# Kernel tuning notes

Measured on AMD Instinct MI355X. Metric: run time of the kernel, lower is better.

Reference implementation:

```python
import jax, jax.numpy as jnp
from jax import lax
import numpy as np

D_MODEL = 1024
BATCH = 32
SEQ = 2048
DEPTH = 2

CHUNK = 64
N_BRANCH = 4
D_MIX = 512
LRU_BLOCKS = 8
LRU_BLOCK = D_MIX // LRU_BLOCKS
LRU_CONV = 4
LRU_C = 8.0
SCONV_WIDTH = 3
RWKV_HEAD = 64
RWKV_HEADS = D_MIX // RWKV_HEAD
DECAY_LORA = 64
ICLR_LORA = 64
GATE_LORA = 128
GN_EPS = RWKV_HEAD * 1e-5
ATT_HEAD = 64
ATT_HEADS = D_MIX // ATT_HEAD
LEFT_CHUNKS = 8
BAND = (LEFT_CHUNKS + 1) * CHUNK
REL_CLIP = 128
NEG_INF = -1e30
D_FF = 4 * D_MODEL
D_PLE = 256
ALPHA = (2 * DEPTH) ** 0.25
BETA = (8 * DEPTH) ** -0.25
LN_EPS = 1e-5
COLS_A = 2 * D_MIX
COLS_B = 3 * D_MIX
COLS_C = 3 * D_MIX + DECAY_LORA + ICLR_LORA + GATE_LORA
COLS_D = 3 * D_MIX
IN_COLS = COLS_A + COLS_B + COLS_C + COLS_D
IN_SPLITS = (COLS_A, COLS_A + COLS_B, COLS_A + COLS_B + COLS_C)
RWKV_SPLITS = (D_MIX, 2 * D_MIX, 3 * D_MIX, 3 * D_MIX + DECAY_LORA, 3 * D_MIX + DECAY_LORA + ICLR_LORA)


def layer_norm(x, g, b):
    xf = x.astype(jnp.float32)
    mu = xf.mean(-1, keepdims=True)
    var = jnp.square(xf - mu).mean(-1, keepdims=True)
    return ((xf - mu) * lax.rsqrt(var + LN_EPS) * g + b).astype(x.dtype)


def causal_dwconv(x, w):
    k_width, chans = w.shape
    return lax.conv_general_dilated(x, w[:, None, :], window_strides=(1,), padding=[(k_width - 1, 0)],
                                    dimension_numbers=('NWC', 'WIO', 'NWC'), feature_group_count=chans)


def token_shift(z):
    return jnp.pad(z, ((0, 0), (1, 0), (0, 0)))[:, :-1]


def _linear_combine(left, right):
    a_l, b_l = left
    a_r, b_r = right
    return a_l * a_r, a_r * b_l + b_r


def rglru_branch(xa, ya, conv_w, conv_b, wr, br, wi, bi, lam):
    bsz, seq, _ = xa.shape
    xc = causal_dwconv(xa, conv_w) + conv_b
    xg = xc.reshape(bsz, seq, LRU_BLOCKS, LRU_BLOCK)
    r = jax.nn.sigmoid(jnp.einsum('bsgi,gij->bsgj', xg, wr).reshape(bsz, seq, D_MIX) + br)
    i = jax.nn.sigmoid(jnp.einsum('bsgi,gij->bsgj', xg, wi).reshape(bsz, seq, D_MIX) + bi)
    log_a = -LRU_C * r.astype(jnp.float32) * jax.nn.softplus(-lam.astype(jnp.float32))
    a = jnp.exp(log_a)
    u = (i * xc).astype(jnp.float32) * jnp.sqrt(-jnp.expm1(2.0 * log_a))
    _, h = lax.associative_scan(_linear_combine, (a, u), axis=1)
    return h.astype(xa.dtype) * jax.nn.gelu(ya, approximate=True)


def short_conv_branch(b_gate, c_gate, xh, conv_w):
    return b_gate * causal_dwconv(c_gate * xh, conv_w)


def rwkv7_branch(z, mu, w0, w2, a0, a2, g2, k_k, k_a, r_k, gn_g, gn_b):
    bsz, seq, _ = z.shape
    f32 = jnp.float32
    z = z + (token_shift(z) - z) * mu
    r, k, v, wd, ad, gd = jnp.split(z, RWKV_SPLITS, axis=-1)
    w_log = -jax.nn.softplus(-(w0 + jnp.tanh(wd) @ w2).astype(f32)) - 0.5
    decay = jnp.exp(-jnp.exp(w_log))
    a = jax.nn.sigmoid(a0 + ad @ a2)
    g = jax.nn.sigmoid(gd) @ g2

    def heads(t):
        return t.astype(f32).reshape(bsz, seq, RWKV_HEADS, RWKV_HEAD)

    kk = heads(k * k_k)
    kk = kk / jnp.maximum(jnp.sqrt(jnp.sum(kk * kk, axis=-1, keepdims=True)), 1e-12)
    k = heads(k * (1.0 + (a - 1.0) * k_a))
    r, v, a, decay = heads(r), heads(v), heads(a), heads(decay)

    def time_major(t):
        return jnp.moveaxis(t, 1, 0)

    def step(state, inp):
        r_t, w_t, k_t, v_t, a_t, b_t = inp
        sa = jnp.einsum('bhvk,bhk->bhv', state, a_t)
        state = (state * w_t[:, :, None, :] + sa[..., None] * b_t[:, :, None, :]
                 + v_t[..., None] * k_t[:, :, None, :])
        return state, jnp.einsum('bhvk,bhk->bhv', state, r_t)

    state0 = jnp.zeros((bsz, RWKV_HEADS, RWKV_HEAD, RWKV_HEAD), f32)
    _, o = lax.scan(step, state0, (time_major(r), time_major(decay), time_major(k), time_major(v),
                                   time_major(-kk), time_major(kk * a)))
    o = jnp.moveaxis(o, 0, 1)
    mean = o.mean(-1, keepdims=True)
    var = jnp.square(o - mean).mean(-1, keepdims=True)
    o = ((o - mean) * lax.rsqrt(var + GN_EPS) * gn_g.reshape(RWKV_HEADS, RWKV_HEAD)
         + gn_b.reshape(RWKV_HEADS, RWKV_HEAD))
    o = o + jnp.sum(r * k * r_k, axis=-1, keepdims=True) * v
    return (o.reshape(bsz, seq, D_MIX) * g).astype(z.dtype)


def chunk_attention(q, k, v, rel_bias):
    bsz, seq, _ = q.shape
    n_chunks = seq // CHUNK

    def heads(t):
        return t.reshape(bsz, seq, ATT_HEADS, ATT_HEAD).transpose(0, 2, 1, 3)

    q = heads(q) * (ATT_HEAD ** -0.5)
    pad = ((0, 0), (0, 0), (BAND - CHUNK, 0), (0, 0))
    k = jnp.pad(heads(k), pad)
    v = jnp.pad(heads(v), pad)
    rel = (BAND - CHUNK) + np.arange(CHUNK)[:, None] - np.arange(BAND)[None, :]
    bias = rel_bias[:, np.clip(rel, -REL_CLIP, REL_CLIP) + REL_CLIP].astype(jnp.float32)
    band_offsets = jnp.arange(BAND)

    def one_chunk(c):
        start = c * CHUNK
        qc = lax.dynamic_slice_in_dim(q, start, CHUNK, axis=2)
        kc = lax.dynamic_slice_in_dim(k, start, BAND, axis=2)
        vc = lax.dynamic_slice_in_dim(v, start, BAND, axis=2)
        s = jnp.einsum('bhqd,bhkd->bhqk', qc, kc).astype(jnp.float32) + bias
        valid = (start - (BAND - CHUNK) + band_offsets) >= 0
        s = jnp.where(valid, s, NEG_INF)
        pr = jax.nn.softmax(s, axis=-1).astype(vc.dtype)
        return jnp.einsum('bhqk,bhkd->bhqd', pr, vc)

    o = lax.map(one_chunk, jnp.arange(n_chunks))
    return o.transpose(1, 0, 3, 2, 4).reshape(bsz, seq, D_MIX)


def setup_inputs(seed: int = 0) -> dict:
    key = jax.random.key(seed)
    keys = iter(jax.random.split(key, 48))
    f32 = jnp.float32
    L = DEPTH

    def nrm(shape, scale):
        return jax.random.normal(next(keys), shape, f32) * scale

    x = nrm((BATCH, SEQ, D_MODEL), 1.0)
    p = nrm((DEPTH, BATCH, SEQ, D_PLE), 1.0)
    w_in = nrm((L, D_MODEL, IN_COLS), D_MODEL ** -0.5)
    lru_conv_w = nrm((L, LRU_CONV, D_MIX), LRU_CONV ** -0.5)
    lru_conv_b = nrm((L, D_MIX), 0.01)
    lru_wr = nrm((L, LRU_BLOCKS, LRU_BLOCK, LRU_BLOCK), LRU_BLOCK ** -0.5)
    lru_br = nrm((L, D_MIX), 0.01)
    lru_wi = nrm((L, LRU_BLOCKS, LRU_BLOCK, LRU_BLOCK), LRU_BLOCK ** -0.5)
    lru_bi = nrm((L, D_MIX), 0.01)
    a_pow = jax.random.uniform(next(keys), (L, D_MIX), f32, 0.9, 0.999)
    s_lam = a_pow ** (1.0 / LRU_C)
    lru_lambda = jnp.log(s_lam) - jnp.log1p(-s_lam)
    sconv_w = nrm((L, SCONV_WIDTH, D_MIX), SCONV_WIDTH ** -0.5)
    rwkv_mu = jax.random.uniform(next(keys), (L, COLS_C), f32)
    rwkv_w0 = jax.random.uniform(next(keys), (L, D_MIX), f32, -6.0, -1.0)
    rwkv_w2 = nrm((L, DECAY_LORA, D_MIX), 0.1)
    rwkv_a0 = nrm((L, D_MIX), 0.1)
    rwkv_a2 = nrm((L, ICLR_LORA, D_MIX), ICLR_LORA ** -0.5)
    rwkv_g2 = nrm((L, GATE_LORA, D_MIX), GATE_LORA ** -0.5)
    rwkv_k_k = 0.85 + nrm((L, D_MIX), 0.02)
    rwkv_k_a = 1.0 + nrm((L, D_MIX), 0.02)
    rwkv_r_k = nrm((L, RWKV_HEADS, RWKV_HEAD), 0.1)
    rwkv_gn_g = 1.0 + nrm((L, D_MIX), 0.02)
    rwkv_gn_b = nrm((L, D_MIX), 0.01)
    rel_bias = nrm((ATT_HEADS, 2 * REL_CLIP + 1), 0.5)
    w_branch = nrm((L, N_BRANCH, D_MIX, D_MODEL), D_MIX ** -0.5 * BETA)
    w_gate = nrm((L, N_BRANCH, D_MODEL, D_MODEL), D_MODEL ** -0.5)
    b_gate = nrm((L, N_BRANCH, D_MODEL), 0.01)
    w_out = nrm((L, D_MODEL, D_MODEL), D_MODEL ** -0.5 * BETA)
    ln1_g = 1.0 + nrm((L, D_MODEL), 0.02)
    ln1_b = nrm((L, D_MODEL), 0.01)
    w_ff1 = nrm((L, D_MODEL, D_FF), D_MODEL ** -0.5)
    w_ff2 = nrm((L, D_FF, D_MODEL), D_FF ** -0.5 * BETA)
    w_ple = nrm((L, D_PLE, D_MODEL), D_PLE ** -0.5)
    w_ple_gate = nrm((L, D_MODEL, D_MODEL), D_MODEL ** -0.5)
    b_ple_gate = nrm((L, D_MODEL), 0.01)
    ln2_g = 1.0 + nrm((L, D_MODEL), 0.02)
    ln2_b = nrm((L, D_MODEL), 0.01)
    return {'x': x, 'p': p, 'w_in': w_in,
            'lru_conv_w': lru_conv_w, 'lru_conv_b': lru_conv_b, 'lru_wr': lru_wr, 'lru_br': lru_br,
            'lru_wi': lru_wi, 'lru_bi': lru_bi, 'lru_lambda': lru_lambda,
            'sconv_w': sconv_w,
            'rwkv_mu': rwkv_mu, 'rwkv_w0': rwkv_w0, 'rwkv_w2': rwkv_w2, 'rwkv_a0': rwkv_a0,
            'rwkv_a2': rwkv_a2, 'rwkv_g2': rwkv_g2, 'rwkv_k_k': rwkv_k_k, 'rwkv_k_a': rwkv_k_a,
            'rwkv_r_k': rwkv_r_k, 'rwkv_gn_g': rwkv_gn_g, 'rwkv_gn_b': rwkv_gn_b,
            'rel_bias': rel_bias, 'w_branch': w_branch, 'w_gate': w_gate, 'b_gate': b_gate,
            'w_out': w_out, 'ln1_g': ln1_g, 'ln1_b': ln1_b, 'w_ff1': w_ff1, 'w_ff2': w_ff2,
            'w_ple': w_ple, 'w_ple_gate': w_ple_gate, 'b_ple_gate': b_ple_gate,
            'ln2_g': ln2_g, 'ln2_b': ln2_b}


def reference(x, p, w_in, lru_conv_w, lru_conv_b, lru_wr, lru_br, lru_wi, lru_bi, lru_lambda,
              sconv_w, rwkv_mu, rwkv_w0, rwkv_w2, rwkv_a0, rwkv_a2, rwkv_g2, rwkv_k_k, rwkv_k_a,
              rwkv_r_k, rwkv_gn_g, rwkv_gn_b, rel_bias, w_branch, w_gate, b_gate, w_out, ln1_g, ln1_b,
              w_ff1, w_ff2, w_ple, w_ple_gate, b_ple_gate, ln2_g, ln2_b):
    for l in range(DEPTH):
        h = x @ w_in[l]
        h_a, h_b, h_c, h_d = jnp.split(h, IN_SPLITS, axis=-1)
        xa, ya = jnp.split(h_a, 2, axis=-1)
        y_a = rglru_branch(xa, ya, lru_conv_w[l], lru_conv_b[l], lru_wr[l], lru_br[l],
                           lru_wi[l], lru_bi[l], lru_lambda[l])
        b_g, c_g, xh = jnp.split(h_b, 3, axis=-1)
        y_b = short_conv_branch(b_g, c_g, xh, sconv_w[l])
        y_c = rwkv7_branch(h_c, rwkv_mu[l], rwkv_w0[l], rwkv_w2[l], rwkv_a0[l], rwkv_a2[l], rwkv_g2[l],
                           rwkv_k_k[l], rwkv_k_a[l], rwkv_r_k[l], rwkv_gn_g[l], rwkv_gn_b[l])
        q, k, v = jnp.split(h_d, 3, axis=-1)
        y_d = chunk_attention(q, k, v, rel_bias)
        branches = (y_a, y_b, y_c, y_d)
        merged = jax.nn.sigmoid(x @ w_gate[l, 0] + b_gate[l, 0]) * (branches[0] @ w_branch[l, 0])
        for n in range(1, N_BRANCH):
            merged = merged + jax.nn.sigmoid(x @ w_gate[l, n] + b_gate[l, n]) * (branches[n] @ w_branch[l, n])
        x = layer_norm(ALPHA * x + merged @ w_out[l], ln1_g[l], ln1_b[l])
        ff = jnp.square(jax.nn.relu(x @ w_ff1[l])) @ w_ff2[l]
        ple = (p[l] @ w_ple[l]) * jax.nn.sigmoid(x @ w_ple_gate[l] + b_ple_gate[l])
        x = layer_norm(ALPHA * x + ff + ple, ln2_g[l], ln2_b[l])
    return x
```

## Files before the change

kernel.hip:

```cpp
#include <hip/hip_runtime.h>
#include <hip/hip_cooperative_groups.h>
#include <cstdio>
#include <cstdint>
namespace cg = cooperative_groups;

#ifndef REPK
#define REPK -1
#endif
#ifndef REPN
#define REPN 1
#endif
#ifndef REP_LRU
#define REP_LRU 1
#endif
#ifndef REP_RWKV
#define REP_RWKV 1
#endif
#ifndef REP_SV
#define REP_SV 1
#endif
#ifndef ONE_LAUNCH
#define ONE_LAUNCH 1
#endif

#define LAS __attribute__((address_space(3)))
typedef unsigned short bf16_t;
typedef short bf16x8 __attribute__((ext_vector_type(8)));
typedef short bf16x4 __attribute__((ext_vector_type(4)));
typedef float f32x4 __attribute__((ext_vector_type(4)));
typedef float f32x2 __attribute__((ext_vector_type(2)));
typedef unsigned u32x4 __attribute__((ext_vector_type(4)));
typedef unsigned u32x2 __attribute__((ext_vector_type(2)));

constexpr int D = 1024, BATCH = 32, SEQ = 2048, DEPTH = 2, MTOK = BATCH * SEQ;
constexpr int DMIX = 512, INC = 5888, DFF = 4096, DPLE = 256;
constexpr int COL_A = 0, COL_B = 1024, COL_C = 2560, COL_D = 4352;
constexpr float ALPHA = 1.4142135623730951f;
constexpr float LN_EPS = 1e-5f, GN_EPS = 64e-5f;

constexpr size_t MiB = 1ull << 20;
constexpr size_t WS_XB = 0, WS_WT = 128 * MiB, WS_PB = 180 * MiB, WS_H = 212 * MiB, WS_VT = 948 * MiB;
constexpr size_t WO_IN = 0, WO_G = 6029312, WO_B = WO_G + 4194304, WO_OUT4 = WO_B + 2097152, WO_FF1 = WO_OUT4 + 4194304,
                 WO_FF2 = WO_FF1 + 4194304, WO_PLE = WO_FF2 + 4194304, WO_PLEG = WO_PLE + 262144;
constexpr int LDS_BYTES = 131072 + 16 + 8256;
constexpr size_t WS_BAR = 1012 * MiB;

struct Params {
    const float* in[36];
    float* out;
    unsigned char* ws;
};

__device__ __forceinline__ float bf2f(unsigned v) { return __uint_as_float(v << 16); }
typedef __bf16 bf16x2_t __attribute__((ext_vector_type(2)));
__device__ __forceinline__ unsigned cvt_pk_bf16(float lo, float hi) { f32x2 v = {lo, hi}; bf16x2_t b = __builtin_convertvector(v, bf16x2_t); unsigned r; __builtin_memcpy(&r, &b, 4); return r; }
__device__ __forceinline__ bf16_t f2bf(float f) { return (bf16_t)(cvt_pk_bf16(f, 0.f) & 0xffffu); }
__device__ __forceinline__ float fexp(float x) { return __builtin_amdgcn_exp2f(x * 1.4426950408889634f); }
__device__ __forceinline__ float flog(float x) { return __builtin_amdgcn_logf(x) * 0.6931471805599453f; }
__device__ __forceinline__ float ftanh(float x) { return 1.0f - 2.0f * __builtin_amdgcn_rcpf(1.0f + fexp(2.0f * x)); }
__device__ __forceinline__ float flog1p_small(float x) { return flog(1.0f + x); }
__device__ __forceinline__ float fneg_expm1(float t) { return 1.0f - fexp(t); }
__device__ __forceinline__ float sigmoidf_(float x) { return __builtin_amdgcn_rcpf(1.0f + fexp(-x)); }
__device__ __forceinline__ float wave_sum(float v) {
    v += __int_as_float(__builtin_amdgcn_update_dpp(0, __float_as_int(v), 0xB1, 0xF, 0xF, true));
    v += __int_as_float(__builtin_amdgcn_update_dpp(0, __float_as_int(v), 0x4E, 0xF, 0xF, true));
    v += __int_as_float(__builtin_amdgcn_update_dpp(0, __float_as_int(v), 0x141, 0xF, 0xF, true));
    v += __int_as_float(__builtin_amdgcn_update_dpp(0, __float_as_int(v), 0x140, 0xF, 0xF, true));
    const float s0 = __int_as_float(__builtin_amdgcn_readlane(__float_as_int(v), 0)), s1 = __int_as_float(__builtin_amdgcn_readlane(__float_as_int(v), 16));
    const float s2 = __int_as_float(__builtin_amdgcn_readlane(__float_as_int(v), 32)), s3 = __int_as_float(__builtin_amdgcn_readlane(__float_as_int(v), 48));
    return (s0 + s1) + (s2 + s3);
}
template <int N> __device__ __forceinline__ void wave_sum_n(float (&v)[N]) {
#pragma unroll
    for (int i = 0; i < N; ++i) v[i] += __int_as_float(__builtin_amdgcn_update_dpp(0, __float_as_int(v[i]), 0xB1, 0xF, 0xF, true));
#pragma unroll
    for (int i = 0; i < N; ++i) v[i] += __int_as_float(__builtin_amdgcn_update_dpp(0, __float_as_int(v[i]), 0x4E, 0xF, 0xF, true));
#pragma unroll
    for (int i = 0; i < N; ++i) v[i] += __int_as_float(__builtin_amdgcn_update_dpp(0, __float_as_int(v[i]), 0x141, 0xF, 0xF, true));
#pragma unroll
    for (int i = 0; i < N; ++i) v[i] += __int_as_float(__builtin_amdgcn_update_dpp(0, __float_as_int(v[i]), 0x140, 0xF, 0xF, true));
#pragma unroll
    for (int i = 0; i < N; ++i) v[i] += __int_as_float(__builtin_amdgcn_update_dpp(0, __float_as_int(v[i]), 0x142, 0xA, 0xF, false));
#pragma unroll
    for (int i = 0; i < N; ++i) v[i] += __int_as_float(__builtin_amdgcn_update_dpp(0, __float_as_int(v[i]), 0x143, 0xC, 0xF, false));
#pragma unroll
    for (int i = 0; i < N; ++i) v[i] = __int_as_float(__builtin_amdgcn_readlane(__float_as_int(v[i]), 63));
}
__device__ __forceinline__ float shflx(float v, int lane, int m) { return __int_as_float(__builtin_amdgcn_ds_bpermute((lane ^ m) << 2, __float_as_int(v))); }
__device__ __forceinline__ void unpack8(u32x4 u, float* f) {
#pragma unroll
    for (int i = 0; i < 4; ++i) { f[2 * i] = __uint_as_float(u[i] << 16); f[2 * i + 1] = __uint_as_float(u[i] & 0xffff0000u); }
}
__device__ __forceinline__ u32x4 pack8(const float* f) {
    u32x4 u;
#pragma unroll
    for (int i = 0; i < 4; ++i) u[i] = cvt_pk_bf16(f[2 * i], f[2 * i + 1]);
    return u;
}

namespace pg8 {
constexpr int BM = 256, BK = 64, HALF = 128, HTB = HALF * BK * 2, STAGE_BYTES = 8 * HTB, NXCD = 8, WGM = 8;
__host__ __device__ __forceinline__ int lds_byte(int r, int c) { const int st = (r >> 4) * 2 + (c >> 5), rr = r & 15, cc = c & 31, ob = rr * 64 + cc * 2; return st * 1024 + (ob ^ (((ob >> 9) & 1) << 5)); }
__host__ __device__ __forceinline__ void stage_rc(int b, int& R, int& C) { const int st = b / 1024, sb = b % 1024, swz = sb ^ (((sb >> 9) & 1) << 5); R = (st >> 1) * 16 + swz / 64; C = (st & 1) * 32 + (swz % 64) / 2; }
__host__ __device__ __forceinline__ int perm32(int rho) { const int n = rho >> 4, i = rho & 15; return 8 * (i >> 2) + 4 * n + (i & 3); }
struct Unit { int pm, pn; };
struct Gemm { const bf16_t* A; const bf16_t* Bt; int M, N, K, lda, ldb; };
struct StaticOrder {
    int nM, nN, nwg, G, c, merge;
    __device__ void init(int M, int N, int G_, int c_, int merge_) { merge = merge_; nM = M / BM; nN = (merge_ ? N / 4 : N) / BM; nwg = nM * nN; G = G_; c = c_; }
    __device__ bool next(int i, Unit& u) const {
        int n = 0; if (merge) { n = i & 3; i >>= 2; }
        const long L = (long)i * G + c; if (L >= nwg) return false;
        int wgid = (int)L; { const int q = nwg / NXCD, r = nwg % NXCD, xcd = wgid % NXCD, off = wgid / NXCD; wgid = (xcd < r ? xcd * (q + 1) : r * (q + 1) + (xcd - r) * q) + off; }
        const int nig = WGM * nN, gid = wgid / nig, fm = gid * WGM, gsz = (nM - fm) < WGM ? (nM - fm) : WGM;
        u.pm = fm + ((wgid % nig) % gsz); u.pn = (wgid % nig) / gsz + n * nN; return true;
    }
};

struct Epi {
    int mode;
    int act;
    bf16_t* ob; int ldo;
    const float* bias;
    bf16_t* io2;
    const float* resf;
    const bf16_t* aux;
    __device__ __forceinline__ void operator()(const f32x4 (&acc)[2][2][4][2], const Unit& u, int wr, int wc, int fr, int fq, LAS unsigned char* dump) const {
        int row0 = u.pm * BM + wr * 64 + fr, col0 = u.pn * BM + wc * 32 + 8 * fq;
        asm volatile("" : "+v"(row0), "+v"(col0));
        float bv[2][8];
        if (mode == 1 || mode == 3) {
#pragma unroll
            for (int bj = 0; bj < 2; ++bj) { const f32x4 b0 = *(const f32x4*)(bias + col0 + bj * HALF), b1 = *(const f32x4*)(bias + col0 + bj * HALF + 4);
#pragma unroll
                for (int j = 0; j < 4; ++j) { bv[bj][j] = b0[j]; bv[bj][4 + j] = b1[j]; } }
        }
        if (mode != 0) {
#pragma unroll
            for (int ai = 0; ai < 2; ++ai)
#pragma unroll
                for (int m = 0; m < 4; ++m)
#pragma unroll
                    for (int bj = 0; bj < 2; ++bj) {
                        const size_t row = (size_t)(row0 + ai * HALF + m * 16); const int col = col0 + bj * HALF;
                        const void* p0 = (mode == 2) ? (resf ? (const void*)(resf + row * D + col) : (const void*)(io2 + row * D + col)) : (const void*)(ob + row * ldo + col);
                        __builtin_amdgcn_global_load_lds((const unsigned*)p0, (LAS unsigned*)dump, 16, 0, 0);
                        if (mode == 2 && aux) __builtin_amdgcn_global_load_lds((const unsigned*)(aux + row * D + col), (LAS unsigned*)dump, 16, 0, 0);
                    }
        }
#pragma unroll
        for (int aim = 0; aim < 4; ++aim) {
            const int ai = aim >> 1, mh = aim & 1;
            u32x4 L0[4], L1[4];
            if (mode != 0) {
#pragma unroll
                for (int m2 = 0; m2 < 2; ++m2)
#pragma unroll
                    for (int bj = 0; bj < 2; ++bj) {
                        const int m = mh * 2 + m2;
                        const size_t row = (size_t)(row0 + ai * HALF + m * 16); const int col = col0 + bj * HALF, e = m2 * 2 + bj;
                        if (mode == 1) L0[e] = *(const u32x4*)(ob + row * ldo + col);
                        else if (mode == 3) { L0[e] = *(const u32x4*)(ob + row * ldo + col);
                            if (col >= D) L1[e] = *(const u32x4*)(io2 + row * D + (col & (D - 1))); }
                        else { if (resf) { L0[e] = *(const u32x4*)(resf + row * D + col); L1[e] = *(const u32x4*)(resf + row * D + col + 4); }
                               else { L0[e] = *(const u32x4*)(io2 + row * D + col); if (aux) L1[e] = *(const u32x4*)(aux + row * D + col); } }
                    }
            }
#pragma unroll
            for (int m2 = 0; m2 < 2; ++m2)
#pragma unroll
                for (int bj = 0; bj < 2; ++bj) {
                    const int m = mh * 2 + m2;
                    const size_t row = (size_t)(row0 + ai * HALF + m * 16); const int col = col0 + bj * HALF, e = m2 * 2 + bj;
                    float v[8];
#pragma unroll
                    for (int j = 0; j < 4; ++j) { v[j] = acc[ai][bj][m][0][j]; v[4 + j] = acc[ai][bj][m][1][j]; }
                    if (mode == 0) {
                        if (act == 1) {
#pragma unroll
                            for (int j = 0; j < 8; ++j) { const float t = fmaxf(v[j], 0.f); v[j] = t * t; }
                        }
                        *(u32x4*)(ob + row * ldo + col) = pack8(v);
                    } else if (mode == 1) {
                        float a[8]; unpack8(L0[e], a);
#pragma unroll
                        for (int j = 0; j < 8; ++j) v[j] = sigmoidf_(v[j] + bv[bj][j]) * a[j];
                        *(u32x4*)(ob + row * ldo + col) = pack8(v);
                    } else if (mode == 3) {
                        float a[8]; unpack8(L0[e], a);
#pragma unroll
                        for (int j = 0; j < 8; ++j) v[j] = sigmoidf_(v[j] + bv[bj][j]) * a[j];
                        if (col >= D) { float q[8]; unpack8(L1[e], q);
#pragma unroll
                            for (int j = 0; j < 8; ++j) v[j] += q[j]; }
                        *(u32x4*)(io2 + row * D + (col & (D - 1))) = pack8(v);
                    } else {
                        float r[8];
                        if (resf) {
#pragma unroll
                            for (int j = 0; j < 4; ++j) { r[j] = __uint_as_float(L0[e][j]); r[4 + j] = __uint_as_float(L1[e][j]); } }
                        else unpack8(L0[e], r);
#pragma unroll
                        for (int j = 0; j < 8; ++j) v[j] += ALPHA * r[j];
                        if (aux) { float a[8]; unpack8(L1[e], a);
#pragma unroll
                            for (int j = 0; j < 8; ++j) v[j] += a[j]; }
                        *(u32x4*)(io2 + row * D + col) = pack8(v);
                    }
                }
        }
    }
};

__device__ __forceinline__ void gemm_phase(const int tid, LAS unsigned char* lds, const Gemm g, const StaticOrder& S, const Epi& E) {
    const int wid = __builtin_amdgcn_readfirstlane(tid >> 6), lane = tid & 63, wr = wid >> 2, wc = wid & 3, fr = lane & 15, fq = lane >> 4;
    const int K = g.K, nt = K / BK;
    unsigned voffA[2], voffB[2];
#pragma unroll
    for (int i = 0; i < 2; ++i) { int R, C; stage_rc(tid * 16 + i * 8192, R, C); const int Rb = (R & ~31) + perm32(R & 31);
        voffA[i] = (unsigned)(R * g.lda + C) * 2u; voffB[i] = (unsigned)(Rb * g.ldb + C) * 2u; }
    const size_t kstep = (size_t)(BK * 2);
    const size_t hstepA = (size_t)HALF * g.lda * 2, hstepB = (size_t)HALF * g.ldb * 2;
    const size_t tstepA = 2 * hstepA, tstepB = 2 * hstepB;
    const unsigned ldsw = (unsigned)wid * 1024u;
    const int aoff = lds_byte(wr * 64 + fr, fq * 8), boff = lds_byte(wc * 32 + fr, fq * 8);
#define PG8_SA(b, h) (((b) * 2 + (h)) * HTB)
#define PG8_SB(b, h) ((4 + (b) * 2 + (h)) * HTB)
#define PG8_STAGE(bufoff, gbase, voff) do { _Pragma("unroll") for (int _i = 0; _i < 2; ++_i) \
        __builtin_amdgcn_global_load_lds((const unsigned*)((const char*)(gbase) + (voff)[_i]), (LAS unsigned*)(lds + (bufoff) + ldsw + _i * 8192), 16, 0, 0); } while (0)
#define PG8_LDA(dst, b, h) do { _Pragma("unroll") for (int m = 0; m < 4; ++m) _Pragma("unroll") for (int k = 0; k < 2; ++k) dst[m][k] = *(const LAS bf16x8*)(lds + PG8_SA(b, h) + aoff + m * 2048 + k * 1024); } while (0)
#define PG8_LDB(dst, b, h) do { _Pragma("unroll") for (int n = 0; n < 2; ++n) _Pragma("unroll") for (int k = 0; k < 2; ++k) dst[n][k] = *(const LAS bf16x8*)(lds + PG8_SB(b, h) + boff + n * 2048 + k * 1024); } while (0)
#define PG8_MMA(ai, bj, At, Bt) do { __builtin_amdgcn_s_setprio(1); _Pragma("unroll") for (int m = 0; m < 4; ++m) _Pragma("unroll") for (int n = 0; n < 2; ++n) _Pragma("unroll") for (int k = 0; k < 2; ++k) \
        acc[ai][bj][m][n] = __builtin_amdgcn_mfma_f32_16x16x32_bf16(Bt[n][k], At[m][k], acc[ai][bj][m][n], 0, 0, 0); __builtin_amdgcn_s_setprio(0); } while (0)
#define PG8_WAIT_V(n) asm volatile("s_waitcnt vmcnt(" #n ")" ::: "memory")
#define PG8_WAIT_L(n) asm volatile("s_waitcnt lgkmcnt(" #n ")" ::: "memory")
#define PG8_BAR __builtin_amdgcn_s_barrier()
#define PG8_SCHED __builtin_amdgcn_sched_barrier(0)
    Unit cur, nxt; int ui = 0;
    if (!S.next(0, cur)) return;
    f32x4 acc[2][2][4][2];
#pragma unroll
    for (int a = 0; a < 2; ++a)
#pragma unroll
        for (int b = 0; b < 2; ++b)
#pragma unroll
            for (int m = 0; m < 4; ++m)
#pragma unroll
                for (int n = 0; n < 2; ++n) acc[a][b][m][n] = (f32x4){0.f, 0.f, 0.f, 0.f};
    bf16x8 At[4][2], B0[2][2], B1[2][2];
    const char* cA = (const char*)g.A + (size_t)cur.pm * tstepA; const char* cB = (const char*)g.Bt + (size_t)cur.pn * tstepB;
    PG8_STAGE(PG8_SB(0, 0), cB, voffB); PG8_STAGE(PG8_SA(0, 0), cA, voffA); PG8_STAGE(PG8_SB(0, 1), cB + hstepB, voffB); PG8_STAGE(PG8_SA(0, 1), cA + hstepA, voffA);
    if (wr == 1) PG8_BAR;
    PG8_WAIT_V(4); PG8_BAR;
    PG8_STAGE(PG8_SB(1, 0), cB + kstep, voffB); PG8_STAGE(PG8_SA(1, 0), cA + kstep, voffA); PG8_STAGE(PG8_SB(1, 1), cB + hstepB + kstep, voffB);
    PG8_WAIT_V(6); PG8_BAR;
    for (;;) {
        const bool has_next = S.next(ui + 1, nxt);
        const char* nA = has_next ? (const char*)g.A + (size_t)nxt.pm * tstepA : cA; const char* nB = has_next ? (const char*)g.Bt + (size_t)nxt.pn * tstepB : cB;
        for (int t = 0; t < nt; t += 2) {
            const bool last = (t == nt - 2);
            const char* a1 = cA + (size_t)(t + 1) * kstep;
            const char* a2 = last ? nA : cA + (size_t)(t + 2) * kstep; const char* b2 = last ? nB : cB + (size_t)(t + 2) * kstep;
            const char* a3 = a2 + kstep; const char* b3 = b2 + kstep;
            PG8_LDB(B0, 0, 0); PG8_SCHED; PG8_LDA(At, 0, 0); PG8_STAGE(PG8_SA(1, 1), a1 + hstepA, voffA);
            PG8_WAIT_L(8); PG8_BAR; PG8_WAIT_L(0); PG8_MMA(0, 0, At, B0); PG8_BAR; PG8_SCHED;
            PG8_LDB(B1, 0, 1); PG8_STAGE(PG8_SB(0, 0), b2, voffB);
            PG8_BAR; PG8_WAIT_L(0); PG8_MMA(0, 1, At, B1); PG8_BAR;
            PG8_LDA(At, 0, 1); PG8_STAGE(PG8_SA(0, 0), a2, voffA);
            PG8_BAR; PG8_WAIT_L(0); PG8_MMA(1, 0, At, B0); PG8_BAR; PG8_SCHED;
            PG8_STAGE(PG8_SB(0, 1), b2 + hstepB, voffB);
            PG8_WAIT_V(6); PG8_BAR; PG8_MMA(1, 1, At, B1); PG8_BAR;
            PG8_LDB(B0, 1, 0); PG8_SCHED; PG8_LDA(At, 1, 0); PG8_STAGE(PG8_SA(0, 1), a2 + hstepA, voffA);
            PG8_WAIT_L(8); PG8_BAR; PG8_WAIT_L(0); PG8_MMA(0, 0, At, B0); PG8_BAR; PG8_SCHED;
            PG8_LDB(B1, 1, 1); PG8_STAGE(PG8_SB(1, 0), b3, voffB);
            PG8_BAR; PG8_WAIT_L(0); PG8_MMA(0, 1, At, B1); PG8_BAR;
            PG8_LDA(At, 1, 1); PG8_STAGE(PG8_SA(1, 0), a3, voffA);
            PG8_BAR; PG8_WAIT_L(0); PG8_MMA(1, 0, At, B0); PG8_BAR; PG8_SCHED;
            PG8_STAGE(PG8_SB(1, 1), b3 + hstepB, voffB);
            PG8_WAIT_V(6); PG8_BAR; PG8_MMA(1, 1, At, B1); PG8_BAR;
        }
        if (wr == 0) PG8_BAR;
        E(acc, cur, wr, wc, fr, fq, lds + 131088 + ldsw);
        if (!has_next) break;
#pragma unroll
        for (int a = 0; a < 2; ++a)
#pragma unroll
            for (int b = 0; b < 2; ++b)
#pragma unroll
                for (int m = 0; m < 4; ++m)
#pragma unroll
                    for (int n = 0; n < 2; ++n) acc[a][b][m][n] = (f32x4){0.f, 0.f, 0.f, 0.f};
        cur = nxt; cA = nA; cB = nB; ++ui;
        if (wr == 1) PG8_BAR;
    }
    PG8_WAIT_V(0);
    PG8_BAR;
#undef PG8_SA
#undef PG8_SB
#undef PG8_STAGE
#undef PG8_LDA
#undef PG8_LDB
#undef PG8_MMA
#undef PG8_WAIT_V
#undef PG8_WAIT_L
#undef PG8_BAR
#undef PG8_SCHED
}
}

#define LDS_BARRIER() do { asm volatile("s_waitcnt lgkmcnt(0)" ::: "memory"); __builtin_amdgcn_s_barrier(); asm volatile("" ::: "memory"); } while (0)

__device__ __forceinline__ void tconv(const int tid_, const int bid_, const int gdim_, float* tile, const float* __restrict__ src, int K, int N, bf16_t* __restrict__ dst, int ldd) {
    const int tn = N / 64, nt = (K / 64) * tn;
    const int r = tid_ >> 3, c = (tid_ & 7) * 8;
    int t = bid_;
    f32x4 a, b;
    if (t < nt) { const f32x4* s = (const f32x4*)(src + (size_t)((t / tn) * 64 + r) * N + (t % tn) * 64 + c); a = s[0]; b = s[1]; }
    for (; t < nt; t += gdim_) {
        const int k0 = (t / tn) * 64, n0 = (t % tn) * 64;
#pragma unroll
        for (int j = 0; j < 4; ++j) { tile[r * 65 + c + j] = a[j]; tile[r * 65 + c + 4 + j] = b[j]; }
        const int t2 = t + gdim_;
        if (t2 < nt) { const f32x4* s = (const f32x4*)(src + (size_t)((t2 / tn) * 64 + r) * N + (t2 % tn) * 64 + c); a = s[0]; b = s[1]; }
        LDS_BARRIER();
        float v[8];
#pragma unroll
        for (int j = 0; j < 8; ++j) v[j] = tile[(c + j) * 65 + r];
        *(u32x4*)(dst + (size_t)(n0 + r) * ldd + k0 + c) = pack8(v);
        LDS_BARRIER();
    }
}
__device__ __forceinline__ void econv(const int tid_, const int bid_, const int gdim_, const float* __restrict__ src, bf16_t* __restrict__ dst, size_t n) {
    const size_t nth = (size_t)gdim_ * 512;
    for (size_t i = ((size_t)bid_ * 512 + tid_) * 8; i < n; i += nth * 8) {
        const f32x4 a = *(const f32x4*)(src + i), b = *(const f32x4*)(src + i + 4);
        float v[8] = {a[0], a[1], a[2], a[3], b[0], b[1], b[2], b[3]};
        *(u32x4*)(dst + i) = pack8(v);
    }
}

__device__ __forceinline__ void ln_phase(const int tid_, const int bid_, const int gdim_, bf16_t* xio, const float* __restrict__ g, const float* __restrict__ b, float* outf) {
    const int lane = tid_ & 63, wid = tid_ >> 6;
    const int nw = gdim_ * 8;
    float gg[16], bb[16];
#pragma unroll
    for (int i = 0; i < 2; ++i)
#pragma unroll
        for (int j = 0; j < 8; ++j) { gg[i * 8 + j] = g[i * 512 + lane * 8 + j]; bb[i * 8 + j] = b[i * 512 + lane * 8 + j]; }
    for (int row = bid_ * 8 + wid; row < MTOK; row += nw) {
        bf16_t* p = xio + (size_t)row * D + lane * 8;
        float v[16]; unpack8(*(const u32x4*)p, v); unpack8(*(const u32x4*)(p + 512), v + 8);
        float s = 0.f;
#pragma unroll
        for (int j = 0; j < 16; ++j) s += v[j];
        const float mean = wave_sum(s) * (1.0f / D);
        float q = 0.f;
#pragma unroll
        for (int j = 0; j < 16; ++j) { const float d = v[j] - mean; q += d * d; }
        const float rstd = __builtin_amdgcn_rsqf(wave_sum(q) * (1.0f / D) + LN_EPS);
#pragma unroll
        for (int j = 0; j < 16; ++j) v[j] = (v[j] - mean) * rstd * gg[j] + bb[j];
        if (!outf) { *(u32x4*)p = pack8(v); *(u32x4*)(p + 512) = pack8(v + 8); }
        else { float* o = outf + (size_t)row * D + lane * 8;
            *(f32x4*)o = (f32x4){v[0], v[1], v[2], v[3]}; *(f32x4*)(o + 4) = (f32x4){v[4], v[5], v[6], v[7]};
            *(f32x4*)(o + 512) = (f32x4){v[8], v[9], v[10], v[11]}; *(f32x4*)(o + 516) = (f32x4){v[12], v[13], v[14], v[15]}; }
    }
}

__device__ __forceinline__ void sconv_phase(const int tid_, const int bid_, const int gdim_, const bf16_t* __restrict__ h, const float* __restrict__ w  , bf16_t* __restrict__ yb) {
    const size_t nth = (size_t)gdim_ * 512;
    for (size_t idx = (size_t)bid_ * 512 + tid_; idx < (size_t)MTOK * 64; idx += nth) {
        const int tok = (int)(idx >> 6), c8 = (int)(idx & 63) * 8, t = tok & (SEQ - 1);
        float acc[8];
#pragma unroll
        for (int j = 0; j < 8; ++j) acc[j] = 0.f;
#pragma unroll
        for (int k = 0; k < 3; ++k) {
            const int tt = t - 2 + k;
            if (tt >= 0) {
                const bf16_t* row = h + (size_t)(tok - 2 + k) * INC + COL_B;
                float cgv[8], xh[8]; unpack8(*(const u32x4*)(row + 512 + c8), cgv); unpack8(*(const u32x4*)(row + 1024 + c8), xh);
                const f32x4 w0 = *(const f32x4*)(w + k * 512 + c8), w1 = *(const f32x4*)(w + k * 512 + c8 + 4);
#pragma unroll
                for (int j = 0; j < 4; ++j) { acc[j] += w0[j] * (cgv[j] * xh[j]); acc[4 + j] += w1[j] * (cgv[4 + j] * xh[4 + j]); }
            }
        }
        float bg[8]; unpack8(*(const u32x4*)(h + (size_t)tok * INC + COL_B + c8), bg);
#pragma unroll
        for (int j = 0; j < 8; ++j) acc[j] *= bg[j];
        *(u32x4*)(yb + (size_t)tok * DMIX + c8) = pack8(acc);
    }
}

__device__ __forceinline__ void vtrans_phase(const int tid_, const int bid_, const int gdim_, bf16_t* tile  , const bf16_t* __restrict__ h, bf16_t* __restrict__ vt) {
    const int r = tid_ >> 3, c = (tid_ & 7) * 8;
    int it = bid_;
    u32x4 u;
    if (it < BATCH * 8 * 32) { const int bh = it >> 5, tc = it & 31; u = *(const u32x4*)(h + (size_t)((bh >> 3) * SEQ + tc * 64 + r) * INC + COL_D + 1024 + (bh & 7) * 64 + c); }
    for (; it < BATCH * 8 * 32; it += gdim_) {
        const int bh = it >> 5, tc = it & 31;
#pragma unroll
        for (int j = 0; j < 4; ++j) { tile[(c + 2 * j) * 72 + r] = (bf16_t)(u[j] & 0xffffu); tile[(c + 2 * j + 1) * 72 + r] = (bf16_t)(u[j] >> 16); }
        const int i2 = it + gdim_;
        if (i2 < BATCH * 8 * 32) { const int bh2 = i2 >> 5, tc2 = i2 & 31; u = *(const u32x4*)(h + (size_t)((bh2 >> 3) * SEQ + tc2 * 64 + r) * INC + COL_D + 1024 + (bh2 & 7) * 64 + c); }
        LDS_BARRIER();
        *(u32x4*)(vt + (size_t)(bh * 64 + r) * SEQ + tc * 64 + c) = *(const u32x4*)(tile + r * 72 + c);
        LDS_BARRIER();
    }
}

__device__ __forceinline__ void attn_phase(const int tid_, const int bid_, const int gdim_, unsigned char* ldsb, const bf16_t* __restrict__ h, const bf16_t* __restrict__ vt, const float* __restrict__ rel_bias, bf16_t* __restrict__ yd) {
    constexpr float L2E = 1.4426950408889634f;
    float* rb = (float*)(ldsb + 131088);
    for (int i = tid_; i < 8 * 257; i += 512) rb[i] = rel_bias[i] * L2E;
    __syncthreads();
    const int lane = tid_ & 63, wid = __builtin_amdgcn_readfirstlane(tid_ >> 6), lr = lane & 15, quad = lane >> 4;
    const int nw = gdim_ * 8;
    unsigned char* wl = ldsb + wid * 16384;
    const int krow = lane >> 3, kchunk = (lane & 7) ^ (krow & 7);
    const int vrow = lane >> 2, vchunk = (lane & 3) ^ ((vrow >> 2) & 3);
    int koff[2][2], voff[4];
#pragma unroll
    for (int tt = 0; tt < 2; ++tt)
#pragma unroll
        for (int dh = 0; dh < 2; ++dh) { const int row = (lr >> 2) * 8 + tt * 4 + (lr & 3); koff[tt][dh] = row * 128 + (((dh * 4 + quad) ^ (row & 7)) * 16); }
#pragma unroll
    for (int dt = 0; dt < 4; ++dt) { const int d = dt * 16 + lr; voff[dt] = 4096 + d * 64 + ((quad ^ ((d >> 2) & 3)) * 16); }
    int it = 0;
    for (int item0 = bid_ * 8 + wid; item0 < BATCH * 8 * 32; item0 += nw, ++it) {
        const int c = ((item0 & 31) + 8 * it) & 31, hh = (item0 >> 5) & 7, b = item0 >> 8;
        const int q0 = c * 64;
        const bf16_t* hb = h + (size_t)b * SEQ * INC + COL_D + hh * 64;
        bf16x8 qf[4][2];
        asm volatile("s_waitcnt lgkmcnt(0)" ::: "memory");
        {
            const bf16_t* qg = hb + (size_t)(q0 + krow) * INC + kchunk * 8;
#pragma unroll
            for (int i = 0; i < 8; ++i) __builtin_amdgcn_global_load_lds((const unsigned*)(qg + (size_t)i * 8 * INC), (LAS unsigned*)(wl + 8192 + i * 1024), 16, 0, 0);
        }
        const bf16_t* vb = vt + (size_t)((b * 8 + hh) * 64) * SEQ;
        const float* rbh = rb + hh * 257;
        const float cb2 = rbh[256];
        f32x4 oacc[4][4];
#pragma unroll
        for (int qi = 0; qi < 4; ++qi)
#pragma unroll
            for (int dt = 0; dt < 4; ++dt) oacc[qi][dt] = (f32x4){0.f, 0.f, 0.f, 0.f};
        float mrun[4] = {-1e30f, -1e30f, -1e30f, -1e30f}, lsum[4] = {0.f, 0.f, 0.f, 0.f};
        const int kstart = (c > 8 ? c - 8 : 0) * 64, kend = c * 64 + 64;
        const bf16_t* kg = hb + 512 + (size_t)krow * INC + kchunk * 8;
        const bf16_t* vg = vb + (size_t)vrow * SEQ + vchunk * 8;
#define AT_LOAD(buf, kt) do { _Pragma("unroll") for (int i = 0; i < 4; ++i) \
                __builtin_amdgcn_global_load_lds((const unsigned*)(kg + (size_t)((kt) + i * 8) * INC), (LAS unsigned*)(wl + (buf) * 8192 + i * 1024), 16, 0, 0); \
            _Pragma("unroll") for (int i = 0; i < 4; ++i) \
                __builtin_amdgcn_global_load_lds((const unsigned*)(vg + (size_t)i * 16 * SEQ + (kt)), (LAS unsigned*)(wl + (buf) * 8192 + 4096 + i * 1024), 16, 0, 0); } while (0)
#define AT_COMPUTE(buf, kt) do { \
            const bool far_ = ((kt) + 31 + 128 <= q0); \
            const unsigned char* bb_ = wl + (buf) * 8192; \
            bf16x8 kf[2][2], vf[4]; \
            _Pragma("unroll") for (int tt = 0; tt < 2; ++tt) _Pragma("unroll") for (int dh = 0; dh < 2; ++dh) kf[tt][dh] = *(const bf16x8*)(bb_ + koff[tt][dh]); \
            _Pragma("unroll") for (int dt = 0; dt < 4; ++dt) vf[dt] = *(const bf16x8*)(bb_ + voff[dt]); \
            _Pragma("unroll") for (int qi = 0; qi < 4; ++qi) { \
                f32x4 s[2]; \
                _Pragma("unroll") for (int tt = 0; tt < 2; ++tt) { f32x4 a = (f32x4){0.f, 0.f, 0.f, 0.f}; \
                    a = __builtin_amdgcn_mfma_f32_16x16x32_bf16(kf[tt][0], qf[qi][0], a, 0, 0, 0); \
                    a = __builtin_amdgcn_mfma_f32_16x16x32_bf16(kf[tt][1], qf[qi][1], a, 0, 0, 0); s[tt] = a; } \
                float mx = -1e30f; \
                if (far_) { _Pragma("unroll") for (int tt = 0; tt < 2; ++tt) _Pragma("unroll") for (int j = 0; j < 4; ++j) { const float v = s[tt][j] * (0.125f * L2E) + cb2; s[tt][j] = v; mx = fmaxf(mx, v); } } \
                else { const int qpos = q0 + qi * 16 + lr; float bz[8]; \
                    _Pragma("unroll") for (int tt = 0; tt < 2; ++tt) _Pragma("unroll") for (int j = 0; j < 4; ++j) { \
                        int rel = qpos - ((kt) + quad * 8 + tt * 4 + j); rel = rel > 128 ? 128 : (rel < -128 ? -128 : rel); bz[tt * 4 + j] = rbh[rel + 128]; } \
                    _Pragma("unroll") for (int tt = 0; tt < 2; ++tt) _Pragma("unroll") for (int j = 0; j < 4; ++j) { \
                        const float v = s[tt][j] * (0.125f * L2E) + bz[tt * 4 + j]; s[tt][j] = v; mx = fmaxf(mx, v); } } \
                mx = fmaxf(mx, shflx(mx, lane, 16)); mx = fmaxf(mx, shflx(mx, lane, 32)); \
                const float mnew = fmaxf(mrun[qi], mx), sc = __builtin_amdgcn_exp2f(mrun[qi] - mnew); \
                mrun[qi] = mnew; \
                float ps = 0.f; float pv[8]; \
                _Pragma("unroll") for (int tt = 0; tt < 2; ++tt) _Pragma("unroll") for (int j = 0; j < 4; ++j) { const float p = __builtin_amdgcn_exp2f(s[tt][j] - mnew); pv[tt * 4 + j] = p; ps += p; } \
                lsum[qi] = lsum[qi] * sc + ps; \
                const u32x4 pu = pack8(pv); bf16x8 pf; __builtin_memcpy(&pf, &pu, 16); \
                _Pragma("unroll") for (int dt = 0; dt < 4; ++dt) { \
                    f32x4 o = oacc[qi][dt]; \
                    _Pragma("unroll") for (int j = 0; j < 4; ++j) o[j] *= sc; \
                    oacc[qi][dt] = __builtin_amdgcn_mfma_f32_16x16x32_bf16(vf[dt], pf, o, 0, 0, 0); } \
            } } while (0)
        AT_LOAD(0, kstart);
        asm volatile("s_waitcnt vmcnt(8)" ::: "memory");
#pragma unroll
        for (int qi = 0; qi < 4; ++qi)
#pragma unroll
            for (int dh = 0; dh < 2; ++dh) { const int row = qi * 16 + lr; qf[qi][dh] = *(const bf16x8*)(wl + 8192 + row * 128 + (((dh * 4 + quad) ^ (row & 7)) * 16)); }
        asm volatile("s_waitcnt lgkmcnt(0)" ::: "memory");
        for (int kt0 = kstart; kt0 < kend; kt0 += 64) {
            AT_LOAD(1, kt0 + 32);
            asm volatile("s_waitcnt vmcnt(8)" ::: "memory");
            AT_COMPUTE(0, kt0);
            if (kt0 + 64 < kend) { AT_LOAD(0, kt0 + 64); asm volatile("s_waitcnt vmcnt(8)" ::: "memory"); }
            else asm volatile("s_waitcnt vmcnt(0)" ::: "memory");
            AT_COMPUTE(1, kt0 + 32);
        }
#undef AT_LOAD
#undef AT_COMPUTE
#pragma unroll
        for (int qi = 0; qi < 4; ++qi) {
            float l = lsum[qi]; l += shflx(l, lane, 16); l += shflx(l, lane, 32);
            const float inv = __builtin_amdgcn_rcpf(l);
#pragma unroll
            for (int dt = 0; dt < 4; ++dt) {
                u32x2 pk; pk[0] = cvt_pk_bf16(oacc[qi][dt][0] * inv, oacc[qi][dt][1] * inv); pk[1] = cvt_pk_bf16(oacc[qi][dt][2] * inv, oacc[qi][dt][3] * inv);
                *(u32x2*)(wl + (qi * 16 + lr) * 136 + (dt * 16 + quad * 4) * 2) = pk;
            }
        }
        asm volatile("" ::: "memory");
#pragma unroll
        for (int i = 0; i < 8; ++i) {
            const int row = i * 8 + krow;
            *(u32x4*)(yd + (size_t)(b * SEQ + q0 + row) * DMIX + hh * 64 + (lane & 7) * 8) = *(const u32x4*)(wl + row * 136 + (lane & 7) * 16);
        }
    }
    __syncthreads();
}

__device__ __forceinline__ void lru_phase(const int tid_, const int bid_, const int gdim_, unsigned char* lds, const bf16_t* __restrict__ h, const float* __restrict__ conv_w, const float* __restrict__ conv_b,
                          const float* __restrict__ wrp, const float* __restrict__ brp, const float* __restrict__ wip, const float* __restrict__ bip,
                          const float* __restrict__ lam, bf16_t* __restrict__ ya_out) {
    bf16_t* WrT = (bf16_t*)lds;
    bf16_t* WiT = WrT + 64 * 72;
    bf16_t* xcb = WiT + 64 * 72;
    bf16_t* xraw = xcb + 64 * 72;
    bf16_t* yraw = xraw + 67 * 64 + 64;
    float* xcf = (float*)(yraw + 64 * 64);
    float* abuf = xcf + 4096;
    float* ubuf = abuf + 4096;
    float* ibuf = ubuf + 4096;
    float* hbuf = ibuf + 4096;
    float* gbuf = xcf;
    const int tid = tid_, lane = tid & 63, wid = tid >> 6, lr = lane & 15, quad = lane >> 4;
    for (int item = bid_; item < BATCH * 8; item += gdim_) {
        const int b = item >> 3, g = item & 7;
        __syncthreads();
        for (int e = tid; e < 4096; e += 512) { const int i = e >> 6, j = e & 63;
            WrT[j * 72 + i] = f2bf(wrp[(size_t)g * 4096 + e]); WiT[j * 72 + i] = f2bf(wip[(size_t)g * 4096 + e]); }
        const int ch = tid & 63, trow = tid >> 6;
        const int cg_ = g * 64 + ch;
        const float cw0 = conv_w[cg_], cw1 = conv_w[512 + cg_], cw2 = conv_w[1024 + cg_], cw3 = conv_w[1536 + cg_], cb = conv_b[cg_];
        const int r8 = tid >> 3, pc = (tid & 7) * 8;
        const bf16_t* hrow = h + (size_t)(b * SEQ + r8) * INC + COL_A + g * 64 + pc;
        u32x4 xa16 = *(const u32x4*)hrow, ya16 = *(const u32x4*)(hrow + 512), prev16 = (u32x4){0u, 0u, 0u, 0u};
        float hstate = 0.f;
        for (int tc = 0; tc < SEQ / 64; ++tc) {
            const int t0 = tc * 64;
            *(u32x4*)(xraw + (3 + r8) * 64 + pc) = xa16; *(u32x4*)(yraw + r8 * 64 + pc) = ya16;
            if (r8 >= 61) *(u32x4*)(xraw + (r8 - 61) * 64 + pc) = prev16;
            prev16 = xa16;
            if (tc + 1 < SEQ / 64) { const bf16_t* nx = hrow + (size_t)(t0 + 64) * INC; xa16 = *(const u32x4*)nx; ya16 = *(const u32x4*)(nx + 512); }
            LDS_BARRIER();
#pragma unroll
            for (int i = 0; i < 8; ++i) {
                const int tl = trow + 8 * i;
                const float x3 = bf2f(xraw[tl * 64 + ch]), x2 = bf2f(xraw[(tl + 1) * 64 + ch]), x1 = bf2f(xraw[(tl + 2) * 64 + ch]), x0 = bf2f(xraw[(tl + 3) * 64 + ch]);
                const float xc = cw3 * x0 + cw2 * x1 + cw1 * x2 + cw0 * x3 + cb;
                xcf[tl * 64 + ch] = xc; xcb[tl * 72 + ch] = f2bf(xc);
            }
            LDS_BARRIER();
            {
                const int tt = wid & 3, which = wid >> 2;
                const bf16_t* WT = which ? WiT : WrT;
                const bf16x8 a0 = *(const bf16x8*)(xcb + (tt * 16 + lr) * 72 + quad * 8), a1 = *(const bf16x8*)(xcb + (tt * 16 + lr) * 72 + 32 + quad * 8);
#pragma unroll
                for (int jt = 0; jt < 4; ++jt) {
                    const bf16x8 b0 = *(const bf16x8*)(WT + (jt * 16 + lr) * 72 + quad * 8), b1 = *(const bf16x8*)(WT + (jt * 16 + lr) * 72 + 32 + quad * 8);
                    f32x4 cacc = (f32x4){0.f, 0.f, 0.f, 0.f};
                    cacc = __builtin_amdgcn_mfma_f32_16x16x32_bf16(a0, b0, cacc, 0, 0, 0);
                    cacc = __builtin_amdgcn_mfma_f32_16x16x32_bf16(a1, b1, cacc, 0, 0, 0);
                    const int j = jt * 16 + lr, cj = g * 64 + j;
                    if (which == 0) {
                        const float bias = brp[cj], lm = lam[cj];
                        const float sp = fmaxf(-lm, 0.f) + flog1p_small(fexp(-fabsf(lm)));
#pragma unroll
                        for (int jj = 0; jj < 4; ++jj) {
                            const int tl = tt * 16 + quad * 4 + jj;
                            const float r = sigmoidf_(cacc[jj] + bias);
// ... 392 lines not shown
```

Measured before the change: 9.712 ms.

## Restructure GEMM main loop into four phases with merged MMA pairs

Reworks the ping-pong GEMM K-loop from eight barrier-separated MMA sub-steps into four phases. Each phase loads both B fragments, issues two MMA groups back to back, and moves global-to-LDS staging to new slots with different vmcnt waits. The stage address offsets are simplified to one base plus a computed 64-row stride, and accumulator zeroing moves after the prologue loads. The aim is fewer barriers and waitcnt stalls per K-step, at the cost of more fragment registers live at once and a changed load/consume ordering that depends on the new wait counts being correct.

Result: no change. 9.638 ms (-0.8%).

```diff
diff --git a/kernel.hip b/kernel.hip
--- a/kernel.hip
+++ b/kernel.hip
@@ -215,19 +215,23 @@
 __device__ __forceinline__ void gemm_phase(const int tid, LAS unsigned char* lds, const Gemm g, const StaticOrder& S, const Epi& E) {
     const int wid = __builtin_amdgcn_readfirstlane(tid >> 6), lane = tid & 63, wr = wid >> 2, wc = wid & 3, fr = lane & 15, fq = lane >> 4;
     const int K = g.K, nt = K / BK;
-    unsigned voffA[2], voffB[2];
-#pragma unroll
-    for (int i = 0; i < 2; ++i) { int R, C; stage_rc(tid * 16 + i * 8192, R, C); const int Rb = (R & ~31) + perm32(R & 31);
-        voffA[i] = (unsigned)(R * g.lda + C) * 2u; voffB[i] = (unsigned)(Rb * g.ldb + C) * 2u; }
+    unsigned voffA, voffB;
+    { int R, C; stage_rc(tid * 16, R, C); const int Rb = (R & ~31) + perm32(R & 31); voffA = (unsigned)(R * g.lda + C) * 2u; voffB = (unsigned)(Rb * g.ldb + C) * 2u; }
+    const size_t p2A = (size_t)64 * g.lda * 2, p2B = (size_t)64 * g.ldb * 2;
     const size_t kstep = (size_t)(BK * 2);
     const size_t hstepA = (size_t)HALF * g.lda * 2, hstepB = (size_t)HALF * g.ldb * 2;
     const size_t tstepA = 2 * hstepA, tstepB = 2 * hstepB;
     const unsigned ldsw = (unsigned)wid * 1024u;
     const int aoff = lds_byte(wr * 64 + fr, fq * 8), boff = lds_byte(wc * 32 + fr, fq * 8);
+#define XA voffA
+#define XB voffB
+#define p2XA p2A
+#define p2XB p2B
 #define PG8_SA(b, h) (((b) * 2 + (h)) * HTB)
 #define PG8_SB(b, h) ((4 + (b) * 2 + (h)) * HTB)
-#define PG8_STAGE(bufoff, gbase, voff) do { _Pragma("unroll") for (int _i = 0; _i < 2; ++_i) \
-        __builtin_amdgcn_global_load_lds((const unsigned*)((const char*)(gbase) + (voff)[_i]), (LAS unsigned*)(lds + (bufoff) + ldsw + _i * 8192), 16, 0, 0); } while (0)
+#define PG8_STAGE(bufoff, gbase, voff) do { \
+        __builtin_amdgcn_global_load_lds((const unsigned*)((const char*)(gbase) + (voff)), (LAS unsigned*)(lds + (bufoff) + ldsw), 16, 0, 0); \
+        __builtin_amdgcn_global_load_lds((const unsigned*)((const char*)(gbase) + p2##voff + (voff)), (LAS unsigned*)(lds + (bufoff) + ldsw + 8192), 16, 0, 0); } while (0)
 #define PG8_LDA(dst, b, h) do { _Pragma("unroll") for (int m = 0; m < 4; ++m) _Pragma("unroll") for (int k = 0; k < 2; ++k) dst[m][k] = *(const LAS bf16x8*)(lds + PG8_SA(b, h) + aoff + m * 2048 + k * 1024); } while (0)
 #define PG8_LDB(dst, b, h) do { _Pragma("unroll") for (int n = 0; n < 2; ++n) _Pragma("unroll") for (int k = 0; k < 2; ++k) dst[n][k] = *(const LAS bf16x8*)(lds + PG8_SB(b, h) + boff + n * 2048 + k * 1024); } while (0)
 #define PG8_MMA(ai, bj, At, Bt) do { __builtin_amdgcn_s_setprio(1); _Pragma("unroll") for (int m = 0; m < 4; ++m) _Pragma("unroll") for (int n = 0; n < 2; ++n) _Pragma("unroll") for (int k = 0; k < 2; ++k) \
@@ -239,21 +243,22 @@
     Unit cur, nxt; int ui = 0;
     if (!S.next(0, cur)) return;
     f32x4 acc[2][2][4][2];
-#pragma unroll
-    for (int a = 0; a < 2; ++a)
-#pragma unroll
-        for (int b = 0; b < 2; ++b)
-#pragma unroll
-            for (int m = 0; m < 4; ++m)
-#pragma unroll
-                for (int n = 0; n < 2; ++n) acc[a][b][m][n] = (f32x4){0.f, 0.f, 0.f, 0.f};
     bf16x8 At[4][2], B0[2][2], B1[2][2];
     const char* cA = (const char*)g.A + (size_t)cur.pm * tstepA; const char* cB = (const char*)g.Bt + (size_t)cur.pn * tstepB;
-    PG8_STAGE(PG8_SB(0, 0), cB, voffB); PG8_STAGE(PG8_SA(0, 0), cA, voffA); PG8_STAGE(PG8_SB(0, 1), cB + hstepB, voffB); PG8_STAGE(PG8_SA(0, 1), cA + hstepA, voffA);
+    PG8_STAGE(PG8_SB(0, 0), cB, XB); PG8_STAGE(PG8_SB(0, 1), cB + hstepB, XB); PG8_STAGE(PG8_SA(0, 0), cA, XA); PG8_STAGE(PG8_SA(0, 1), cA + hstepA, XA);
     if (wr == 1) PG8_BAR;
-    PG8_WAIT_V(4); PG8_BAR;
-    PG8_STAGE(PG8_SB(1, 0), cB + kstep, voffB); PG8_STAGE(PG8_SA(1, 0), cA + kstep, voffA); PG8_STAGE(PG8_SB(1, 1), cB + hstepB + kstep, voffB);
+    PG8_WAIT_V(2); PG8_BAR;
+    PG8_STAGE(PG8_SB(1, 0), cB + kstep, XB); PG8_STAGE(PG8_SA(1, 0), cA + kstep, XA); PG8_STAGE(PG8_SB(1, 1), cB + hstepB + kstep, XB);
     PG8_WAIT_V(6); PG8_BAR;
+    PG8_SCHED;
+#pragma unroll
+    for (int a = 0; a < 2; ++a)
+#pragma unroll
+        for (int b = 0; b < 2; ++b)
+#pragma unroll
+            for (int m = 0; m < 4; ++m)
+#pragma unroll
+                for (int n = 0; n < 2; ++n) acc[a][b][m][n] = (f32x4){0.f, 0.f, 0.f, 0.f};
     for (;;) {
         const bool has_next = S.next(ui + 1, nxt);
         const char* nA = has_next ? (const char*)g.A + (size_t)nxt.pm * tstepA : cA; const char* nB = has_next ? (const char*)g.Bt + (size_t)nxt.pn * tstepB : cB;
@@ -262,22 +267,14 @@
             const char* a1 = cA + (size_t)(t + 1) * kstep;
             const char* a2 = last ? nA : cA + (size_t)(t + 2) * kstep; const char* b2 = last ? nB : cB + (size_t)(t + 2) * kstep;
             const char* a3 = a2 + kstep; const char* b3 = b2 + kstep;
-            PG8_LDB(B0, 0, 0); PG8_SCHED; PG8_LDA(At, 0, 0); PG8_STAGE(PG8_SA(1, 1), a1 + hstepA, voffA);
-            PG8_WAIT_L(8); PG8_BAR; PG8_WAIT_L(0); PG8_MMA(0, 0, At, B0); PG8_BAR; PG8_SCHED;
-            PG8_LDB(B1, 0, 1); PG8_STAGE(PG8_SB(0, 0), b2, voffB);
-            PG8_BAR; PG8_WAIT_L(0); PG8_MMA(0, 1, At, B1); PG8_BAR;
-            PG8_LDA(At, 0, 1); PG8_STAGE(PG8_SA(0, 0), a2, voffA);
-            PG8_BAR; PG8_WAIT_L(0); PG8_MMA(1, 0, At, B0); PG8_BAR; PG8_SCHED;
-            PG8_STAGE(PG8_SB(0, 1), b2 + hstepB, voffB);
-            PG8_WAIT_V(6); PG8_BAR; PG8_MMA(1, 1, At, B1); PG8_BAR;
-            PG8_LDB(B0, 1, 0); PG8_SCHED; PG8_LDA(At, 1, 0); PG8_STAGE(PG8_SA(0, 1), a2 + hstepA, voffA);
-            PG8_WAIT_L(8); PG8_BAR; PG8_WAIT_L(0); PG8_MMA(0, 0, At, B0); PG8_BAR; PG8_SCHED;
-            PG8_LDB(B1, 1, 1); PG8_STAGE(PG8_SB(1, 0), b3, voffB);
-            PG8_BAR; PG8_WAIT_L(0); PG8_MMA(0, 1, At, B1); PG8_BAR;
-            PG8_LDA(At, 1, 1); PG8_STAGE(PG8_SA(1, 0), a3, voffA);
-            PG8_BAR; PG8_WAIT_L(0); PG8_MMA(1, 0, At, B0); PG8_BAR; PG8_SCHED;
-            PG8_STAGE(PG8_SB(1, 1), b3 + hstepB, voffB);
-            PG8_WAIT_V(6); PG8_BAR; PG8_MMA(1, 1, At, B1); PG8_BAR;
+            PG8_LDB(B0, 0, 0); PG8_LDB(B1, 0, 1); PG8_SCHED; PG8_LDA(At, 0, 0); PG8_STAGE(PG8_SA(1, 1), a1 + hstepA, XA);
+            PG8_WAIT_V(8); PG8_WAIT_L(0); PG8_BAR; PG8_MMA(0, 0, At, B0); PG8_MMA(0, 1, At, B1); PG8_BAR; PG8_SCHED;
+            PG8_LDA(At, 0, 1); PG8_STAGE(PG8_SB(0, 0), b2, XB); PG8_STAGE(PG8_SB(0, 1), b2 + hstepB, XB); PG8_STAGE(PG8_SA(0, 0), a2, XA);
+            PG8_WAIT_V(8); PG8_WAIT_L(0); PG8_BAR; PG8_MMA(1, 0, At, B0); PG8_MMA(1, 1, At, B1); PG8_BAR; PG8_SCHED;
+            PG8_LDB(B0, 1, 0); PG8_LDB(B1, 1, 1); PG8_SCHED; PG8_LDA(At, 1, 0); PG8_STAGE(PG8_SA(0, 1), a2 + hstepA, XA);
+            PG8_WAIT_V(8); PG8_WAIT_L(0); PG8_BAR; PG8_MMA(0, 0, At, B0); PG8_MMA(0, 1, At, B1); PG8_BAR; PG8_SCHED;
+            PG8_LDA(At, 1, 1); PG8_STAGE(PG8_SB(1, 0), b3, XB); PG8_STAGE(PG8_SB(1, 1), b3 + hstepB, XB); PG8_STAGE(PG8_SA(1, 0), a3, XA);
+            PG8_WAIT_V(8); PG8_WAIT_L(0); PG8_BAR; PG8_MMA(1, 0, At, B0); PG8_MMA(1, 1, At, B1); PG8_BAR; PG8_SCHED;
         }
         if (wr == 0) PG8_BAR;
         E(acc, cur, wr, wc, fr, fq, lds + 131088 + ldsw);
```
